# Optimization experiments

Hardware: AMD Instinct MI355X
Metric: run time of the kernel (lower is better)

## Reference

```python
import jax, jax.numpy as jnp
from jax import lax
import numpy as np

D_MODEL = 1024
BATCH = 8
SEQ = 2048
DEPTH = 4
DEC_BATCH = 128
DEC_SEQ = 4
PAST_LEN = 16384

N_AB_LAYERS = (DEPTH + 1) // 2
N_C_LAYERS = DEPTH // 2
H_A = 8
N_A = 64
C_A = H_A * N_A
W_LORA = 64
A_LORA = 64
G_LORA = 128
A_SHIFT_COLS = 3 * C_A + W_LORA + A_LORA + G_LORA
RWKV_GN_EPS = 64e-5
H_B = 4
DK_B = 128
DV_B = 128
C_B = H_B * DV_B
RET_CHUNK = 128
ROPE_THETA = 10000.0
RET_GN_EPS = 1e-5
AB_COLS = A_SHIFT_COLS + 2 * H_B * DK_B + 2 * C_B
H_C = 8
DK_C = 128
DV_C = 128
C_C = H_C * DV_C
CONV_W = 4
GDN_CHUNK = 64
N_QKV_C = 2 * H_C * DK_C + C_C
C_COLS = N_QKV_C + 2 * H_C + C_C
D_FF = 2816
LN_EPS = 1e-5
DEEPNORM_ALPHA = (2 * DEPTH) ** 0.25
DEEPNORM_BETA = (8 * DEPTH) ** -0.25


def layer_norm(x, g, b):
    xf = x.astype(jnp.float32)
    xc = xf - jnp.mean(xf, -1, keepdims=True)
    var = jnp.mean(xc * xc, -1, keepdims=True)
    return xc * lax.rsqrt(var + LN_EPS) * g + b


def group_norm(x, g, b, eps):
    xf = x.astype(jnp.float32)
    xc = xf - jnp.mean(xf, -1, keepdims=True)
    var = jnp.mean(xc * xc, -1, keepdims=True)
    shp = x.shape[-2:]
    return xc * lax.rsqrt(var + eps) * g.reshape(shp) + b.reshape(shp)


def l2_normalize(x):
    xf = x.astype(jnp.float32)
    return xf * lax.rsqrt(jnp.maximum(jnp.sum(xf * xf, -1, keepdims=True), 1e-12))


def swiglu(x, wg, wu, wd):
    return (jax.nn.silu(x @ wg) * (x @ wu)) @ wd


def rotary(x, pos):
    half = x.shape[-1] // 2
    inv_freq = 1.0 / (ROPE_THETA ** jnp.linspace(0.0, 1.0, half, dtype=jnp.float32))
    ang = pos[:, None] * inv_freq[None, :]
    cos = jnp.cos(ang)[None, :, None, :]
    sin = jnp.sin(ang)[None, :, None, :]
    x1, x2 = x[..., :half], x[..., half:]
    return jnp.concatenate([x1 * cos - x2 * sin, x2 * cos + x1 * sin], -1)


def retention_log_gamma():
    return jnp.log(1.0 - jnp.exp2(-5.0 - jnp.arange(H_B, dtype=jnp.float32)))


def rwkv7_recurrence(r, decay, k, v, kk, a, S0):
    def step(S, inp):
        r_t, w_t, k_t, v_t, kk_t, a_t = inp
        sk = jnp.einsum('bhvk,bhk->bhv', S, kk_t)
        S = (S * w_t[:, :, None, :] - sk[..., None] * (kk_t * a_t)[:, :, None, :]
             + v_t[..., None] * k_t[:, :, None, :])
        return S, jnp.einsum('bhvk,bhk->bhv', S, r_t)
    xs = tuple(jnp.moveaxis(t.astype(jnp.float32), 1, 0) for t in (r, decay, k, v, kk, a))
    S, o = lax.scan(step, S0.astype(jnp.float32), xs)
    return jnp.moveaxis(o, 0, 1), S


def retention_chunked(q, k, v, S0):
    Bn, L, H, DK = q.shape
    DV = v.shape[-1]
    C = RET_CHUNK if L % RET_CHUNK == 0 else L
    n = L // C
    blk = lambda t: t.astype(jnp.float32).reshape(Bn, n, C, H, t.shape[-1]).transpose(1, 0, 3, 2, 4)
    q, k, v = blk(q), blk(k), blk(v)
    lg = retention_log_gamma()
    idx = jnp.arange(C, dtype=jnp.float32)
    rel = idx[:, None] - idx[None, :]
    causal = rel >= 0
    dmat = jnp.where(causal, jnp.exp(jnp.where(causal, rel, 0.0)[None] * lg[:, None, None]), 0.0)
    xi = jnp.exp((idx[None, :] + 1.0) * lg[:, None])[..., None]
    zeta = jnp.exp((C - 1.0 - idx[None, :]) * lg[:, None])[..., None]
    g_chunk = jnp.exp(C * lg)[:, None, None]
    inner = (jnp.einsum('nbhid,nbhjd->nbhij', q, k) * dmat) @ v
    kz = k * zeta

    def step(S, inp):
        q_c, kz_c, v_c = inp
        o = (q_c @ S) * xi
        S = g_chunk * S + jnp.swapaxes(kz_c, -1, -2) @ v_c
        return S, o
    S, cross = lax.scan(step, S0.astype(jnp.float32), (q, kz, v))
    o = (inner + cross).transpose(1, 0, 3, 2, 4).reshape(Bn, L, H, DV)
    return o, S


def gated_delta_chunked(q, k, v, g, beta, S0):
    Bn, L, H, DK = q.shape
    DV = v.shape[-1]
    C = GDN_CHUNK if L % GDN_CHUNK == 0 else L
    n = L // C
    blk4 = lambda t: t.astype(jnp.float32).reshape(Bn, n, C, H, t.shape[-1]).transpose(1, 0, 3, 2, 4)
    blk3 = lambda t: t.astype(jnp.float32).reshape(Bn, n, C, H).transpose(1, 0, 3, 2)
    q = blk4(q) * DK ** -0.5
    k, v = blk4(k), blk4(v)
    g, beta = blk3(g), blk3(beta)
    gc = jnp.cumsum(g, -1)
    idx = jnp.arange(C)
    incl = idx[:, None] >= idx[None, :]
    strict = idx[:, None] > idx[None, :]
    diff = gc[..., :, None] - gc[..., None, :]
    dmat = jnp.where(incl, jnp.exp(jnp.where(incl, diff, 0.0)), 0.0)
    kb = k * beta[..., None]
    A = jnp.where(strict, jnp.einsum('nbhid,nbhjd->nbhij', kb, k) * dmat, 0.0)
    eye = jnp.eye(C, dtype=jnp.float32)
    T = lax.linalg.triangular_solve(A + eye, jnp.broadcast_to(eye, A.shape),
                                    left_side=True, lower=True, unit_diagonal=True)
    u = T @ (v * beta[..., None])
    w = T @ (kb * jnp.exp(gc)[..., None])
    qk = jnp.einsum('nbhid,nbhjd->nbhij', q, k) * dmat
    qg = q * jnp.exp(gc)[..., None]
    kd = k * jnp.exp(gc[..., -1:] - gc)[..., None]
    g_last = jnp.exp(gc[..., -1])[..., None, None]

    def step(S, inp):
        u_c, w_c, qk_c, qg_c, kd_c, gl_c = inp
        v_new = u_c - w_c @ S
        o = qg_c @ S + qk_c @ v_new
        S = gl_c * S + jnp.swapaxes(kd_c, -1, -2) @ v_new
        return S, o
    S, o = lax.scan(step, S0.astype(jnp.float32), (u, w, qk, qg, kd, g_last))
    return o.transpose(1, 0, 3, 2, 4).reshape(Bn, L, H, DV), S


def ab_mixer(h, pos, shift_prev, S_rwkv0, S_ret0, p, i):
    Bn, L, _ = h.shape
    z = (h @ p['ab_w_in'][i]).astype(jnp.float32)
    za, zb = z[..., :A_SHIFT_COLS], z[..., A_SHIFT_COLS:]
    za_prev = jnp.concatenate([shift_prev.astype(jnp.float32)[:, None, :], za[:, :-1]], axis=1)
    zs = za + (za_prev - za) * p['rwkv_mu'][i]
    r, k, v, wd, ad, gd = jnp.split(
        zs, (C_A, 2 * C_A, 3 * C_A, 3 * C_A + W_LORA, 3 * C_A + W_LORA + A_LORA), axis=-1)
    w_log = -jax.nn.softplus(-(p['rwkv_w0'][i] + jnp.tanh(wd) @ p['rwkv_w2'][i])) - 0.5
    decay = jnp.exp(-jnp.exp(w_log))
    a = jax.nn.sigmoid(p['rwkv_a0'][i] + ad @ p['rwkv_a2'][i])
    gate = jax.nn.sigmoid(gd) @ p['rwkv_g2'][i]
    split_a = lambda t: t.reshape(Bn, L, H_A, N_A)
    kk = l2_normalize(split_a(k * p['rwkv_k_k'][i]))
    k = k * (1.0 + (a - 1.0) * p['rwkv_k_a'][i])
    r_h, k_h, v_h, a_h = split_a(r), split_a(k), split_a(v), split_a(a)
    o_a, S_rwkv = rwkv7_recurrence(r_h, split_a(decay), k_h, v_h, kk, a_h, S_rwkv0)
    o_a = (group_norm(o_a, p['rwkv_gn_g'][i], p['rwkv_gn_b'][i], RWKV_GN_EPS)
           + jnp.sum(r_h * k_h * p['rwkv_r_k'][i], -1, keepdims=True) * v_h)
    o_a = o_a.reshape(Bn, L, C_A) * gate
    qr, kr, vr, gr = jnp.split(zb, (H_B * DK_B, 2 * H_B * DK_B, 2 * H_B * DK_B + C_B), axis=-1)
    qr = rotary(qr.reshape(Bn, L, H_B, DK_B), pos)
    kr = rotary(kr.reshape(Bn, L, H_B, DK_B), pos) * DK_B ** -0.5
    o_b, S_ret = retention_chunked(qr, kr, vr.reshape(Bn, L, H_B, DV_B), S_ret0)
    o_b = group_norm(o_b, p['ret_gn_g'][i], p['ret_gn_b'][i], RET_GN_EPS).reshape(Bn, L, C_B) * jax.nn.silu(gr)
    out = jnp.concatenate([o_a, o_b], -1) @ p['ab_w_out'][i]
    return out, za[:, -1], S_rwkv, S_ret


def gdn_mixer(h, conv_prev, S0, p, i):
    Bn, L, _ = h.shape
    z = (h @ p['gdn_w_in'][i]).astype(jnp.float32)
    qkv, b_in, a_in, zg = jnp.split(z, (N_QKV_C, N_QKV_C + H_C, N_QKV_C + 2 * H_C), axis=-1)
    xp = jnp.concatenate([conv_prev.astype(jnp.float32), qkv], axis=1)
    cw = p['gdn_conv_w'][i]
    conv = xp[:, 0:L] * cw[0]
    for j in range(1, CONV_W):
        conv = conv + xp[:, j:j + L] * cw[j]
    qkv = jax.nn.silu(conv)
    q, k, v = jnp.split(qkv, (H_C * DK_C, 2 * H_C * DK_C), axis=-1)
    q = l2_normalize(q.reshape(Bn, L, H_C, DK_C))
    k = l2_normalize(k.reshape(Bn, L, H_C, DK_C))
    v = v.reshape(Bn, L, H_C, DV_C)
    beta = jax.nn.sigmoid(b_in)
    g = -jnp.exp(p['gdn_A_log'][i]) * jax.nn.softplus(a_in + p['gdn_dt_bias'][i])
    o, S = gated_delta_chunked(q, k, v, g, beta, S0)
    o = (o * lax.rsqrt(jnp.mean(o * o, -1, keepdims=True) + 1e-6) * p['gdn_norm_g'][i]
         * jax.nn.silu(zg.reshape(Bn, L, H_C, DV_C)))
    return o.reshape(Bn, L, C_C) @ p['gdn_w_out'][i], xp[:, L:], S


def trunk(x, pos0, states, p):
    st_shift, st_rwkv, st_ret, st_conv, st_gdn = states
    pos = pos0 + jnp.arange(x.shape[1], dtype=jnp.float32)
    new_shift, new_rwkv, new_ret, new_conv, new_gdn = [], [], [], [], []
    h = x
    for l in range(DEPTH):
        i = l // 2
        f = swiglu(h, p['ffn_w_gate'][l, 0], p['ffn_w_up'][l, 0], p['ffn_w_down'][l, 0])
        h = layer_norm(DEEPNORM_ALPHA * h + 0.5 * f, p['ln_g'][l, 0], p['ln_b'][l, 0])
        if l % 2 == 0:
            m, s_sh, s_rw, s_rt = ab_mixer(h, pos, st_shift[i], st_rwkv[i], st_ret[i], p, i)
# ... rest of the reference not shown
```

## Files before the change

kernel.hip:

```cpp
#include <hip/hip_runtime.h>
#include <hip/hip_cooperative_groups.h>
#include <cstdio>
#include <cstdint>
namespace cg = cooperative_groups;
__device__ __forceinline__ int mk_ltid() { int t = threadIdx.x; asm volatile("" : "+v"(t)); return t; }
__device__ __forceinline__ int mk_lbid() { int t = blockIdx.x; asm volatile("" : "+s"(t)); return t; }
namespace pg8 {
#define PG8_LAS __attribute__((address_space(3)))
typedef unsigned short bf16_t;
typedef short bf16x8 __attribute__((ext_vector_type(8)));
typedef float f32x4 __attribute__((ext_vector_type(4)));
typedef unsigned u32x4 __attribute__((ext_vector_type(4)));
constexpr int BM = 256, BK = 64, HALF = 128, HTB = HALF * BK * 2  , STAGE_BYTES = 8 * HTB, NXCD = 8, WGM = 8;

__host__ __device__ __forceinline__ int lds_byte(int r, int c) { const int st = (r >> 4) * 2 + (c >> 5), rr = r & 15, cc = c & 31, ob = rr * 64 + cc * 2; return st * 1024 + (ob ^ (((ob >> 9) & 1) << 5)); }
__host__ __device__ __forceinline__ void stage_rc(int b, int& R, int& C) { const int st = b / 1024, sb = b % 1024, swz = sb ^ (((sb >> 9) & 1) << 5); R = (st >> 1) * 16 + swz / 64; C = (st & 1) * 32 + (swz % 64) / 2; }
__host__ __device__ __forceinline__ int perm32(int rho) { const int n = rho >> 4, i = rho & 15; return 8 * (i >> 2) + 4 * n + (i & 3); }

struct Unit { int pm, pn; };
struct Gemm { const bf16_t* A; const bf16_t* Bt; int M, N, K; };

struct StaticOrder {
    int nM, nN, nwg, G, c;
    __host__ __device__ void init(int M, int N, int G_, int c_) { nM = M / BM; nN = N / BM; nwg = nM * nN; G = G_; c = c_; }
// ... 86 lines not shown
            PG8_BAR; PG8_WAIT_L(0); PG8_MMA(1, 0, At, B0); PG8_BAR; PG8_SCHED;
            PG8_STAGE(PG8_SB(0, 1), b2 + hstep, voffB);
            PG8_WAIT_V(6); PG8_BAR; PG8_MMA(1, 1, At, B1); PG8_BAR;
            PG8_LDB(B0, 1, 0); PG8_SCHED; PG8_LDA(At, 1, 0); PG8_STAGE(PG8_SA(0, 1), a2 + hstep, voffA);
            PG8_WAIT_L(8); PG8_BAR; PG8_WAIT_L(0); PG8_MMA(0, 0, At, B0); PG8_BAR; PG8_SCHED;
            PG8_LDB(B1, 1, 1); PG8_STAGE(PG8_SB(1, 0), b3, voffB);
            PG8_BAR; PG8_WAIT_L(0); PG8_MMA(0, 1, At, B1); PG8_BAR;
            PG8_LDA(At, 1, 1); PG8_STAGE(PG8_SA(1, 0), a3, voffA);
            PG8_BAR; PG8_WAIT_L(0); PG8_MMA(1, 0, At, B0); PG8_BAR; PG8_SCHED;
            PG8_STAGE(PG8_SB(1, 1), b3 + hstep, voffB);
            PG8_WAIT_V(6); PG8_BAR; PG8_MMA(1, 1, At, B1); PG8_BAR;
            }
        }
        if constexpr (ALIGN_EPI) { if (wr == 0) PG8_BAR; }
        if constexpr (!Epi::AFTER_DRAIN) { E(acc, cur, wr, wc, fr, fq); S.done(cur); }
        if (!has_next) break;
#pragma unroll
        for (int a = 0; a < 2; ++a)
#pragma unroll
            for (int b = 0; b < 2; ++b)
#pragma unroll
                for (int m = 0; m < 4; ++m)
#pragma unroll
                    for (int n = 0; n < 2; ++n) acc[a][b][m][n] = (f32x4){0.f, 0.f, 0.f, 0.f};
        cur = nxt; cA = nA; cB = nB; ++ui;
        if constexpr (ALIGN_EPI) { if (wr == 1) PG8_BAR; }
    }
    PG8_WAIT_V(0);
    if constexpr (!ALIGN_EPI) { if (wr == 0) PG8_BAR; }
    PG8_BAR;
    if constexpr (Epi::AFTER_DRAIN) { E.fused(acc, cur, wr, wc, fr, fq, lds, wid, lane); S.done(cur); }
#undef PG8_SA
#undef PG8_SB
#undef PG8_STAGE
#undef PG8_LDA
#undef PG8_LDB
#undef PG8_MMA
#undef PG8_WAIT_V
#undef PG8_WAIT_L
#undef PG8_BAR
#undef PG8_SCHED
}
}

namespace mk {
using pg8::bf16_t; using pg8::bf16x8; using pg8::f32x4; using pg8::Unit;
typedef unsigned u32x4 __attribute__((ext_vector_type(4)));
typedef unsigned u32x2 __attribute__((ext_vector_type(2)));

constexpr int M = 16896, MP = 16384, D = 1024, FF = 2816;
constexpr int AB_N = 3840, GD_N = 4352, GD_NREAL = 4112;
constexpr float ALPHA = 1.6817928305074290f;
constexpr int LDS_BYTES = 163840;

constexpr size_t O_PSHIFT = 17301504, O_PRWKV = 17330176, O_PRET = 17854464, O_PCONV = 18903040, O_PGDN = 19050496;
constexpr size_t O_SSHIFT = 21147648, O_SRWKV = 21606400, O_SRET = 29995008, O_SCONV = 46772224, O_SGDN = 49131520;

constexpr size_t WS_WGU = 0;
constexpr size_t WS_WD = WS_WGU + 2ull * 5632 * 1024 * 2;
constexpr size_t WS_WIN = WS_WD + 2ull * 1024 * 2816 * 2;
constexpr size_t WS_WOUT = WS_WIN + 4352ull * 1024 * 2;
constexpr size_t WS_W2T = WS_WOUT + 1024ull * 1024 * 2;
constexpr size_t WS_A2T = WS_W2T + 65536;
constexpr size_t WS_G2T = WS_A2T + 65536;
constexpr size_t WS_X = WS_G2T + 131072;
constexpr size_t WS_HB = WS_X + (size_t)M * 1024 * 4;
constexpr size_t WS_S = WS_HB + (size_t)M * 1024 * 2;
constexpr size_t WS_HID = WS_S;
constexpr size_t WS_OMIX = WS_S;
constexpr size_t WS_ZB = WS_OMIX + (size_t)M * 1024 * 2;
constexpr size_t WS_OPS = WS_ZB + (size_t)M * AB_N * 2;
constexpr size_t WS_GATE = WS_OPS + (size_t)M * 3072 * 4;
constexpr size_t WS_ORAW = WS_GATE + (size_t)M * 512 * 4;
constexpr size_t WS_BONUS = WS_ORAW + (size_t)M * 512 * 4;
constexpr size_t WS_RQ = WS_BONUS + (size_t)M * 8 * 4;
constexpr size_t WS_RK = WS_RQ + (size_t)M * 512 * 2;
constexpr size_t WS_AB_END = WS_RK + (size_t)M * 512 * 2;
constexpr size_t WS_CH = WS_ZB + (size_t)M * GD_N * 2;
constexpr size_t CH_U = 0, CH_W = 32768, CH_QG = 49152, CH_QK = 65536, CH_KDT = 73728, CH_BYTES = 90112;
constexpr int N_CH = 2048 + 1024;
constexpr size_t WS_GL = WS_CH + (size_t)N_CH * CH_BYTES;
constexpr size_t WS_GD_END = WS_GL + N_CH * 4;
constexpr size_t WS_BAR = ((WS_AB_END > WS_GD_END ? WS_AB_END : WS_GD_END) + 255) / 256 * 256;
constexpr size_t WS_NEED = WS_BAR + 16384;

struct Params { const float* in[33]; float* out; unsigned char* ws; };

__device__ __forceinline__ float bf2f(bf16_t h) { return __uint_as_float(((unsigned)h) << 16); }
__device__ __forceinline__ unsigned pk2(float lo, float hi) { unsigned r; asm volatile("v_cvt_pk_bf16_f32 %0, %1, %2" : "=v"(r) : "v"(lo), "v"(hi)); return r; }
__device__ __forceinline__ bf16_t f2bf(float x) { return (bf16_t)(pk2(x, 0.f) & 0xffffu); }
__device__ __forceinline__ float sigm(float x) { return __builtin_amdgcn_rcpf(1.f + __expf(-x)); }
__device__ __forceinline__ float silu(float x) { return x * __builtin_amdgcn_rcpf(1.f + __expf(-x)); }
__device__ __forceinline__ float dppf(float v, const int ctrl_sel) {
    int x = __builtin_bit_cast(int, v), y;
    if (ctrl_sel == 0) y = __builtin_amdgcn_update_dpp(0, x, 0xB1, 0xF, 0xF, true);
    else if (ctrl_sel == 1) y = __builtin_amdgcn_update_dpp(0, x, 0x4E, 0xF, 0xF, true);
    else if (ctrl_sel == 2) y = __builtin_amdgcn_update_dpp(0, x, 0x141, 0xF, 0xF, true);
    else y = __builtin_amdgcn_update_dpp(0, x, 0x140, 0xF, 0xF, true);
    return __builtin_bit_cast(float, y);
}
__device__ __forceinline__ float row16_sum(float v) { v += dppf(v, 0); v += dppf(v, 1); v += dppf(v, 2); v += dppf(v, 3); return v; }
__device__ __forceinline__ float wave_sum(float v) {
#pragma unroll
    for (int o = 1; o < 64; o <<= 1) v += __shfl_xor(v, o);
    return v;
}
#define XB_XCNT(j)  (256  + 64 * (j))
#define XB_XSUB(j)  (1280 + 64 * (j))
#define XB_XGEN(j)  (2304 + 64 * (j))
#define XB_TOP      3328
#define XB_TOPGEN   3392
#define XCD_BAR_WORDS 3456
__device__ __forceinline__ unsigned xb_ld(unsigned* p)              { return __hip_atomic_load(p, __ATOMIC_RELAXED, __HIP_MEMORY_SCOPE_AGENT); }
__device__ __forceinline__ unsigned xb_add(unsigned* p, unsigned v) { return __hip_atomic_fetch_add(p, v, __ATOMIC_RELAXED, __HIP_MEMORY_SCOPE_AGENT); }
__device__ __forceinline__ unsigned xb_xcc_id() { return (unsigned)__builtin_amdgcn_s_getreg((3 << 11) | 20) & 0xFu; }
__device__ __forceinline__ void gbar(unsigned* bar, volatile unsigned* st) {
    asm volatile("s_waitcnt vmcnt(0)" ::: "memory");
    __syncthreads();
    if (mk_ltid() == 0) {
        __builtin_amdgcn_s_waitcnt(0);
        const unsigned x = xb_xcc_id();
        unsigned nloc = st[0], nx = st[1];
        if (nloc == 0u) {
            const unsigned G = gridDim.x;
            unsigned sum, cnt, mine;
            for (;;) {
                sum = 0u; cnt = 0u; mine = 0u;
#pragma unroll
                for (unsigned j = 0; j < 16; ++j) { const unsigned c = xb_ld(&bar[XB_XCNT(j)]); sum += c; cnt += (c > 0u) ? 1u : 0u; mine = (j == x) ? c : mine; }
                if (sum == G) break;
                __builtin_amdgcn_s_sleep(1);
            }
            nloc = mine > 0u ? mine : 1u; nx = cnt > 0u ? cnt : 1u; st[0] = nloc; st[1] = nx;
        }
        const unsigned old = xb_add(&bar[XB_XSUB(x)], 1u);
        const unsigned gen = old / nloc;
        if (old + 1u == (gen + 1u) * nloc) {
            __builtin_amdgcn_fence(__ATOMIC_RELEASE, "agent");
            asm volatile("s_waitcnt vmcnt(0)" ::: "memory");
            const unsigned og = xb_add(&bar[XB_TOP], 1u);
            const unsigned tg = og / nx;
            if (og + 1u == (tg + 1u) * nx) xb_add(&bar[XB_TOPGEN], 1u);
            else while (xb_ld(&bar[XB_TOPGEN]) == tg) __builtin_amdgcn_s_sleep(1);
            __builtin_amdgcn_fence(__ATOMIC_ACQUIRE, "agent");
            xb_add(&bar[XB_XGEN(x)], 1u);
            asm volatile("s_waitcnt vmcnt(0)" ::: "memory");
        } else {
            while (xb_ld(&bar[XB_XGEN(x)]) == gen) __builtin_amdgcn_s_sleep(1);
            __builtin_amdgcn_fence(__ATOMIC_ACQUIRE, "agent");
            asm volatile("s_waitcnt vmcnt(0)" ::: "memory");
        }
    }
    __syncthreads();
}
__device__ __forceinline__ void seq_info(int s, int& row0, int& L) { if (s < 8) { row0 = s * 2048; L = 2048; } else { row0 = MP + (s - 8) * 4; L = 4; } }

struct EpiSwiglu { static constexpr bool PERM = true, AFTER_DRAIN = false; bf16_t* O;
    __device__ __forceinline__ void operator()(const f32x4 (&acc)[2][2][4][2], const Unit& u, int wr, int wc, int fr, int fq) const {
        const int row0 = u.pm * 256 + wr * 64 + fr, col0 = u.pn * 128 + wc * 32 + 8 * fq;
#pragma unroll
        for (int ai = 0; ai < 2; ++ai)
#pragma unroll
            for (int m = 0; m < 4; ++m) {
                bf16_t* rp = O + (size_t)(row0 + ai * 128 + m * 16) * FF + col0;
                const f32x4 g0 = acc[ai][0][m][0], g1 = acc[ai][0][m][1], u0 = acc[ai][1][m][0], u1 = acc[ai][1][m][1];
                u32x4 w;
                w.x = pk2(silu(g0[0]) * u0[0], silu(g0[1]) * u0[1]); w.y = pk2(silu(g0[2]) * u0[2], silu(g0[3]) * u0[3]);
// ... 713 lines not shown
            ss = row16_sum(ss);
            const float rn = rsqrtf(fmaxf(ss, 1e-12f));
            *(f32x4*)base = a * rn; *(f32x4*)(base + 4) = b * rn;
        }
    }
    __syncthreads();
#pragma unroll 1
    for (int rp_ = 0; rp_ < REP_G_MFMA; ++rp_)
#pragma unroll
    for (int tl = 0; tl < 2; ++tl) {
        const int tile = 2 * w + tl, mi = tile >> 2, ni = tile & 3;
        f32x4 akk = (f32x4){0.f, 0.f, 0.f, 0.f}, aqk = akk;
        if (mi * 16 < nvalid) {
#pragma unroll 8
            for (int k0 = 0; k0 < 128; k0 += 4) {
                const float ka = ks[(mi * 16 + r) * LD + k0 + q], kb = ks[(ni * 16 + r) * LD + k0 + q], qa = qs[(mi * 16 + r) * LD + k0 + q];
                akk = __builtin_amdgcn_mfma_f32_16x16x4f32(ka, kb, akk, 0, 0, 0);
                aqk = __builtin_amdgcn_mfma_f32_16x16x4f32(qa, kb, aqk, 0, 0, 0);
            }
        }
#pragma unroll
        for (int j = 0; j < 4; ++j) { const int ii = mi * 16 + q * 4 + j, jj = ni * 16 + r;
            const float dm = (ii >= jj) ? __expf(gcs[ii] - gcs[jj]) : 0.f;
            const float aij = (ii > jj) ? bes[ii] * akk[j] * dm : 0.f;
            As[ii * ALD + jj] = aij; AT[jj * ALD + ii] = aij;
            if (mi * 16 < nvalid) QK[ii * 64 + jj] = f2bf(aqk[j] * 0.08838834764831845f * dm); }
    }
    __syncthreads();
#pragma unroll 1
    for (int rp_ = 0; rp_ < REP_G_QG; ++rp_)
    {
        const float gl = gcs[63];
        const int nrow = (nvalid == 64) ? 64 : 16;
        for (int idx = tid; idx < nrow * 128; idx += 512) { const int t = idx >> 7, d = idx & 127;
            QG[idx] = f2bf(qs[t * LD + d] * 0.08838834764831845f * __expf(gcs[t])); }
        if (nvalid == 64) {
            for (int idx = tid; idx < 64 * 128; idx += 512) { const int d = idx >> 6, t = idx & 63;
                KDT[idx] = f2bf(ks[t * LD + d] * __expf(gl - gcs[t])); }
        } else {
            for (int idx = tid; idx < 16 * 128; idx += 512) { const int d = idx >> 4, t = idx & 15;
                KDT[d * 64 + t] = f2bf(ks[t * LD + d] * __expf(gl - gcs[t])); }
        }
        if (tid == 0) ((float*)(p.ws + WS_GL))[gdn_item_index(s, h, c)] = __expf(gl);
    }
    __syncthreads();
    for (int idx = tid; idx < 64 * 128; idx += 512) { const int t = idx >> 7, d = idx & 127; const float be = bes[t];
        vs[t * LD + d] *= be; ks[t * LD + d] *= be * __expf(gcs[t]); }
    __syncthreads();
    const int nblk = (nvalid + 15) >> 4;
#pragma unroll 1
    for (int blk = 0; blk < 4; ++blk) {
        if (blk >= nblk) continue;
        if (blk > 0) {
#pragma unroll
            for (int tl = 0; tl < 2; ++tl) {
                const int nt = 2 * w + tl; float* bb = (nt < 8 ? vs : ks) + (nt & 7) * 16 + r;
                f32x4 acc = (f32x4){0.f, 0.f, 0.f, 0.f};
                const float* ap = As + (blk * 16 + r) * ALD + q;
                for (int k0 = 0; k0 < blk * 16; k0 += 4)
                    acc = __builtin_amdgcn_mfma_f32_16x16x4f32(ap[k0], bb[(k0 + q) * LD], acc, 0, 0, 0);
#pragma unroll
                for (int j = 0; j < 4; ++j) bb[(blk * 16 + q * 4 + j) * LD] -= acc[j];
            }
            __syncthreads();
        }
        if (tid < 256) {
            const int col = tid & 127; const bool isu = tid < 128;
            float* buf = (isu ? vs : ks) + col;
            float acc[16];
#pragma unroll
            for (int e = 0; e < 16; ++e) acc[e] = buf[(blk * 16 + e) * LD];
#pragma unroll
            for (int e = 1; e < 16; ++e) {
#pragma unroll
                for (int f = 0; f < e; ++f) acc[e] -= As[(blk * 16 + e) * ALD + blk * 16 + f] * acc[f];
            }
#pragma unroll
            for (int e = 0; e < 16; ++e) { const int ii = blk * 16 + e; buf[ii * LD] = acc[e];
                if (isu) U[ii * 128 + col] = acc[e]; else Wd[ii * 128 + col] = f2bf(acc[e]); }
        }
        __syncthreads();
    }
    if (pfv == 0x7fc3u) gcs[0] = 1.f;
}

__device__ __forceinline__ void phase_gdn_chunk(const Params& p, int i, unsigned char* smem) {
    for (int it = mk_lbid(); it < N_CH; it += gridDim.x) {
        int s, h, c;
        if (it < 2048) { s = it >> 8; h = (it >> 5) & 7; c = it & 31; } else { const int k = it - 2048; s = 8 + (k >> 3); h = k & 7; c = 0; }
        const int nit = it + gridDim.x; int pf_row = -1, pf_h = 0;
        if (nit < 2048) { pf_row = (nit >> 8) * 2048 + (nit & 31) * 64; pf_h = (nit >> 5) & 7; }
        gdn_chunk_item(p, i, s, h, c, pf_row, pf_h, smem);
    }
    const bf16_t* ZB = (const bf16_t*)(p.ws + WS_ZB);
    const int gt = mk_lbid() * 512 + mk_ltid(), GT = gridDim.x * 512;
    for (int idx = gt; idx < 136 * 3 * 3072; idx += GT) {
        const int s = idx / (3 * 3072), rem = idx % (3 * 3072), j = rem / 3072, zc = rem % 3072;
        int row0, L; seq_info(s, row0, L);
        const float v = bf2f(ZB[(size_t)(row0 + L - 3 + j) * GD_N + zc]);
        if (s < 8) p.out[O_PCONV + (((size_t)i * 8 + s) * 3 + j) * 3072 + zc] = v;
        else p.out[O_SCONV + (((size_t)i * 128 + (s - 8)) * 3 + j) * 3072 + zc] = v;
    }
}

__device__ __forceinline__ void gdn_scan_item(const Params& p, int i, int s, int h, unsigned char* smem) {
    const int tid = mk_ltid(), lane = tid & 63, w = __builtin_amdgcn_readfirstlane(tid >> 6);
    const int r = lane & 15, q = lane >> 4;
    int row0, L; seq_info(s, row0, L);
    const int nch = (s < 8) ? 32 : 1;
    const bf16_t* ZB = (const bf16_t*)(p.ws + WS_ZB); bf16_t* OMIX = (bf16_t*)(p.ws + WS_OMIX);
    const float* GL = (const float*)(p.ws + WS_GL);
    const float* ng = p.in[31] + i * 128;
    constexpr int LD = 136, VLD = 72, ULD = 132;
    bf16_t* SB = (bf16_t*)smem;
    bf16_t* VN = (bf16_t*)(smem + 34816);
    float* red = (float*)(smem + 53248);
    bf16_t* WL = (bf16_t*)(smem + 53760);
    bf16_t* QGL = (bf16_t*)(smem + 71168);
    bf16_t* QKL = (bf16_t*)(smem + 88576);
    bf16_t* KDL = (bf16_t*)(smem + 97792);
    float* UL = (float*)(smem + 116224);
    f32x4 ST[8];
#pragma unroll
    for (int nt = 0; nt < 8; ++nt) ST[nt] = (f32x4){0.f, 0.f, 0.f, 0.f};
    if (s >= 8) {
        const float* S0 = p.in[6] + (((size_t)i * 128 + (s - 8)) * 8 + h) * 16384;
#pragma unroll
        for (int nt = 0; nt < 8; ++nt) ST[nt] = *(const f32x4*)(S0 + (size_t)(nt * 16 + r) * 128 + 16 * w + q * 4);
    }
    const int mt = w & 3, nh = w >> 2;
    u32x4 pw[2], pq[2], pk, pd[2]; f32x4 pu[4]; float pgl;
    const bool smp = (s >= 8);
#define GDN_PREFETCH(cc) do { const int item_ = gdn_item_index(s, h, (cc)); const unsigned char* rec_ = p.ws + WS_CH + (size_t)item_ * CH_BYTES; \
        const u32x4 z4_ = (u32x4){0u, 0u, 0u, 0u}; \
        _Pragma("unroll") for (int k_ = 0; k_ < 2; ++k_) { const int idx_ = tid + k_ * 512; \
            pw[k_] = (smp && (idx_ >> 4) >= 16) ? z4_ : *(const u32x4*)((const bf16_t*)(rec_ + CH_W) + (idx_ >> 4) * 128 + (idx_ & 15) * 8); \
            pq[k_] = (smp && (idx_ >> 4) >= 16) ? z4_ : *(const u32x4*)((const bf16_t*)(rec_ + CH_QG) + (idx_ >> 4) * 128 + (idx_ & 15) * 8); \
            pd[k_] = (smp && (idx_ & 7) >= 2) ? z4_ : *(const u32x4*)((const bf16_t*)(rec_ + CH_KDT) + (idx_ >> 3) * 64 + (idx_ & 7) * 8); } \
        pk = (smp && (tid >> 3) >= 16) ? z4_ : *(const u32x4*)((const bf16_t*)(rec_ + CH_QK) + (tid >> 3) * 64 + (tid & 7) * 8); \
        _Pragma("unroll") for (int k_ = 0; k_ < 4; ++k_) { const int idx_ = tid + k_ * 512; \
            pu[k_] = (smp && (idx_ >> 5) >= 16) ? (f32x4){0.f, 0.f, 0.f, 0.f} : *(const f32x4*)((const float*)(rec_ + CH_U) + (idx_ >> 5) * 128 + (idx_ & 31) * 4); } \
        pgl = GL[item_]; } while (0)
    GDN_PREFETCH(0);
    for (int c = 0; c < nch; ++c) {
        const float glast = pgl;
        const int rb = row0 + c * 64; const int nvalid = (L - c * 64) < 64 ? (L - c * 64) : 64;
#pragma unroll
        for (int k = 0; k < 2; ++k) { const int idx = tid + k * 512;
            *(u32x4*)(WL + (idx >> 4) * LD + (idx & 15) * 8) = pw[k]; *(u32x4*)(QGL + (idx >> 4) * LD + (idx & 15) * 8) = pq[k];
            *(u32x4*)(KDL + (idx >> 3) * VLD + (idx & 7) * 8) = pd[k]; }
        *(u32x4*)(QKL + (tid >> 3) * VLD + (tid & 7) * 8) = pk;
#pragma unroll
        for (int k = 0; k < 4; ++k) { const int idx = tid + k * 512; *(f32x4*)(UL + (idx >> 5) * ULD + (idx & 31) * 4) = pu[k]; }
#pragma unroll
        for (int nt = 0; nt < 8; ++nt)
#pragma unroll
            for (int j = 0; j < 4; ++j) SB[(16 * w + q * 4 + j) * LD + nt * 16 + r] = f2bf(ST[nt][j]);
        __syncthreads();
        if (c + 1 < nch) GDN_PREFETCH(c + 1);
        bf16_t zgr[4][4];
#pragma unroll
        for (int j = 0; j < 4; ++j) { const int tk = mt * 16 + q * 4 + j; const size_t row = (size_t)(rb + (tk < nvalid ? tk : 0));
#pragma unroll
            for (int n4 = 0; n4 < 4; ++n4) zgr[j][n4] = ZB[row * GD_N + 3088 + h * 128 + (nh * 4 + n4) * 16 + r]; }
        f32x4 aws[4], aqg[4];
#pragma unroll
        for (int n4 = 0; n4 < 4; ++n4) { aws[n4] = (f32x4){0.f, 0.f, 0.f, 0.f}; aqg[n4] = aws[n4]; }
#pragma unroll
        for (int ks = 0; ks < 4; ++ks) {
            const bf16x8 fw = *(const bf16x8*)(WL + (mt * 16 + r) * LD + ks * 32 + q * 8);
            const bf16x8 fq = *(const bf16x8*)(QGL + (mt * 16 + r) * LD + ks * 32 + q * 8);
#pragma unroll
            for (int n4 = 0; n4 < 4; ++n4) {
                const bf16x8 bs = *(const bf16x8*)(SB + ((nh * 4 + n4) * 16 + r) * LD + ks * 32 + q * 8);
                aws[n4] = __builtin_amdgcn_mfma_f32_16x16x32_bf16(fw, bs, aws[n4], 0, 0, 0);
                aqg[n4] = __builtin_amdgcn_mfma_f32_16x16x32_bf16(fq, bs, aqg[n4], 0, 0, 0);
            }
        }
#pragma unroll
        for (int n4 = 0; n4 < 4; ++n4) {
            const int dv = (nh * 4 + n4) * 16 + r;
            float vn[4];
#pragma unroll
            for (int j = 0; j < 4; ++j) vn[j] = UL[(mt * 16 + q * 4 + j) * ULD + dv] - aws[n4][j];
            u32x2 o; o.x = pk2(vn[0], vn[1]); o.y = pk2(vn[2], vn[3]);
            *(u32x2*)(VN + dv * VLD + mt * 16 + q * 4) = o;
        }
        __syncthreads();
#pragma unroll
        for (int ks = 0; ks < 2; ++ks) {
            const bf16x8 fk = *(const bf16x8*)(QKL + (mt * 16 + r) * VLD + ks * 32 + q * 8);
#pragma unroll
            for (int n4 = 0; n4 < 4; ++n4) {
                const bf16x8 bv = *(const bf16x8*)(VN + ((nh * 4 + n4) * 16 + r) * VLD + ks * 32 + q * 8);
                aqg[n4] = __builtin_amdgcn_mfma_f32_16x16x32_bf16(fk, bv, aqg[n4], 0, 0, 0);
            }
        }
        {
            float ssq[4];
#pragma unroll
            for (int j = 0; j < 4; ++j) { float a = 0.f;
#pragma unroll
                for (int n4 = 0; n4 < 4; ++n4) a += aqg[n4][j] * aqg[n4][j];
                ssq[j] = row16_sum(a); }
            if (r == 0) {
#pragma unroll
                for (int j = 0; j < 4; ++j) red[(mt * 16 + q * 4 + j) * 2 + nh] = ssq[j];
            }
        }
#pragma unroll
        for (int nt = 0; nt < 8; ++nt) ST[nt] = ST[nt] * glast;
#pragma unroll
        for (int ks = 0; ks < 2; ++ks) {
            const bf16x8 av = *(const bf16x8*)(VN + (16 * w + r) * VLD + ks * 32 + q * 8);
#pragma unroll
            for (int nt = 0; nt < 8; ++nt) {
                const bf16x8 bk = *(const bf16x8*)(KDL + (nt * 16 + r) * VLD + ks * 32 + q * 8);
                ST[nt] = __builtin_amdgcn_mfma_f32_16x16x32_bf16(av, bk, ST[nt], 0, 0, 0);
            }
        }
        __syncthreads();
#pragma unroll
        for (int j = 0; j < 4; ++j) {
            const int tk = mt * 16 + q * 4 + j;
            if (tk < nvalid) {
                const float rs = rsqrtf((red[tk * 2] + red[tk * 2 + 1]) * (1.f / 128.f) + 1e-6f);
                const size_t row = (size_t)(rb + tk);
#pragma unroll
                for (int n4 = 0; n4 < 4; ++n4) { const int dv = (nh * 4 + n4) * 16 + r;
                    OMIX[row * 1024 + h * 128 + dv] = f2bf(aqg[n4][j] * rs * ng[dv] * silu(bf2f(zgr[j][n4]))); }
            }
        }
    }
#undef GDN_PREFETCH
    float* so = (s < 8) ? p.out + O_PGDN + (((size_t)i * 8 + s) * 8 + h) * 16384 : p.out + O_SGDN + (((size_t)i * 128 + (s - 8)) * 8 + h) * 16384;
#pragma unroll
    for (int nt = 0; nt < 8; ++nt) *(f32x4*)(so + (size_t)(nt * 16 + r) * 128 + 16 * w + q * 4) = ST[nt];
    __syncthreads();
}

__device__ __forceinline__ void phase_gdn_scan(const Params& p, int i, int l, unsigned char* smem) {
    const int bid = mk_lbid(), G = gridDim.x; const int wv = mk_ltid() >> 6;
    if (G == 256) {
        if (bid < 64) gdn_scan_item(p, i, bid >> 3, bid & 7, smem);
        else {
            for (int it = bid - 64; it < 128 * 8; it += 192) gdn_scan_item(p, i, 8 + (it >> 3), it & 7, smem);
            convert_ffn_ahead(p, l, (bid - 64) * 8 + wv, 192 * 8, smem);
        }
    } else {
        for (int it = bid; it < 136 * 8; it += G) { const int s = it >> 3, h = it & 7; gdn_scan_item(p, i, s, h, smem); }
        convert_ffn_ahead(p, l, bid * 8 + wv, G * 8, smem);
    }
}

__global__ void __launch_bounds__(512, 2) mega(Params p) {
    extern __shared__ __attribute__((aligned(16))) unsigned char lds[];
    cg::grid_group grid = cg::this_grid();
    constexpr int NPH = 1 + 4 * 12;
    unsigned* bar = (unsigned*)(p.ws + WS_BAR);
    volatile unsigned* bst = (volatile unsigned*)(lds + LDS_BYTES - 16);
    if (mk_ltid() == 0) { bst[0] = 0u; bst[1] = 0u; }
    if (mk_lbid() == 0) for (int u = mk_ltid(); u < XCD_BAR_WORDS; u += 512) __hip_atomic_store(bar + u, 0u, __ATOMIC_RELAXED, __HIP_MEMORY_SCOPE_AGENT);
    __syncthreads();
#pragma unroll 1
    for (int ph = 0; ph < NPH; ++ph) {
        int l = (ph == 0) ? 0 : (ph - 1) / 12, k = (ph == 0) ? -1 : (ph - 1) % 12;
        asm volatile("" : "+s"(l), "+s"(k));
        const int i = l >> 1; const bool ab = (l & 1) == 0;
        if (k == 6 && !ab) continue;
        unsigned char* ws = p.ws; asm volatile("" : "+s"(ws));
        unsigned char* smem = (unsigned char*)lds;
        PG8_LAS unsigned char* ldsp = (PG8_LAS unsigned char*)lds;
        const int G = gridDim.x, cu = mk_lbid();
#ifndef REPMASK
#define REPMASK 0
#endif
#ifndef REPAB
#define REPAB 3
#endif
        const int nrep = (((REPMASK >> (k + 1)) & 1) && ((REPAB >> (l & 1)) & 1)) ? 2 : 1;
#pragma unroll 1
        for (int rep = 0; rep < nrep; ++rep) {
        if (rep) grid.sync();
        if (k == -1) phase_start(p, smem);
        else if (k == 0 || k == 9) {
            const int j = (k == 9);
            pg8::Gemm g{(const bf16_t*)(ws + WS_HB), (const bf16_t*)(ws + WS_WGU) + (size_t)j * 5632 * 1024, M, 5632, D};
            pg8::StaticOrder S; S.init(g.M, g.N, G, cu); EpiSwiglu E{(bf16_t*)(ws + WS_HID)};
            pg8::gemm_phase<EpiSwiglu, pg8::StaticOrder, true, true>(ldsp, g, S, E);
        } else if (k == 1 || k == 10 || k == 7) {
            const int j = (k == 10);
            pg8::Gemm g{(const bf16_t*)(ws + (k == 7 ? WS_OMIX : WS_HID)), k == 7 ? (const bf16_t*)(ws + WS_WOUT) : (const bf16_t*)(ws + WS_WD) + (size_t)j * 1024 * 2816, MP, D, k == 7 ? D : FF};
            pg8::StaticOrder S; S.init(g.M, g.N, G, cu); EpiResid E{(bf16_t*)(ws + WS_X), (const bf16_t*)(ws + WS_HB), k == 7 ? 1.0f : 0.5f};
            pg8::gemm_phase<EpiResid, pg8::StaticOrder, true, true>(ldsp, g, S, E);
            small_resid_gemm(g.A, g.Bt, g.K, E.X, E.H, E.scale, smem);
        } else if (k == 2 || k == 8 || k == 11) {
            phase_ln(p, l, k == 2 ? 0 : (k == 8 ? 1 : 2), (l == 3 && k == 11));
            if (k == 11 && l < 3) convert_items(p, l + 1, 4, mk_lbid() * 8 + (mk_ltid() >> 6), gridDim.x * 8, smem);
        } else if (k == 3) {
            pg8::Gemm g{(const bf16_t*)(ws + WS_HB), (const bf16_t*)(ws + WS_WIN), M, ab ? AB_N : GD_N, D};
            pg8::StaticOrder S; S.init(g.M, g.N, G, cu); EpiZ E{(bf16_t*)(ws + WS_ZB), g.N};
            pg8::gemm_phase<EpiZ, pg8::StaticOrder, true, true>(ldsp, g, S, E);
        } else if (k == 4) { if (ab) phase_ab_prep(p, i, smem); else phase_gdn_chunk(p, i, smem); }
        else if (k == 5) { if (ab) phase_ab_core(p, i, l, smem); else phase_gdn_scan(p, i, l, smem); }
        else if (k == 6) phase_ab_post(p, i);
        }
        if (ph + 1 < NPH) { if (ph == 0) { grid.sync(); if (mk_ltid() == 0) (void)xb_add(&bar[XB_XCNT(xb_xcc_id())], 1u); } else gbar(bar, bst); }
#ifdef REPSYNC
        if (ph > 0) { gbar(bar, bst); gbar(bar, bst); }
#endif
    }
}
}

extern "C" void kernel_launch(void* const* d_in, const int* in_sizes, int n_in, void* d_out, int out_size, void* d_ws, size_t ws_size, hipStream_t stream) {
    static int grid_blocks = 0;
    if (grid_blocks == 0) {
        if (n_in != 33 || ws_size < mk::WS_NEED) { fprintf(stderr, "kernel_launch: need 33 inputs and %zu bytes of workspace; got %d, %zu\n", (size_t)mk::WS_NEED, n_in, ws_size); grid_blocks = -1; return; }
        int dev = 0, cus = 0, per_cu = 0;
        hipGetDevice(&dev);
        hipDeviceGetAttribute(&cus, hipDeviceAttributeMultiprocessorCount, dev);
        if (hipFuncSetAttribute((const void*)mk::mega, hipFuncAttributeMaxDynamicSharedMemorySize, mk::LDS_BYTES) != hipSuccess) { fprintf(stderr, "kernel_launch: hipFuncSetAttribute failed\n"); grid_blocks = -1; return; }
        if (hipOccupancyMaxActiveBlocksPerMultiprocessor(&per_cu, (const void*)mk::mega, 512, mk::LDS_BYTES) != hipSuccess || per_cu < 1) { fprintf(stderr, "kernel_launch: occupancy query failed (%d)\n", per_cu); (void)hipGetLastError(); per_cu = 1; }
        grid_blocks = cus * 1;
        fprintf(stderr, "kernel_launch: grid %d (cus %d, per_cu %d)\n", grid_blocks, cus, per_cu);
    }
    if (grid_blocks < 0) return;
    mk::Params prm{};
    for (int k = 0; k < 33; ++k) prm.in[k] = (const float*)d_in[k];
    prm.out = (float*)d_out; prm.ws = (unsigned char*)d_ws;
    void* args[] = {&prm};
    hipError_t e = hipLaunchCooperativeKernel((const void*)mk::mega, dim3(grid_blocks), dim3(512), args, mk::LDS_BYTES, stream);
    if (e != hipSuccess) fprintf(stderr, "cooperative launch failed: %s (grid %d)\n", hipGetErrorString(e), grid_blocks);
}
```

Before: 5.861 ms.

## Overlap late GDN chunk preprocessing with the scan phase using per-chunk flags

When the grid has 256 blocks, the chunk phase now only preprocesses the first GDN_LATE chunks of each prompt sequence/head. The remaining chunks, along with the decode items' chunk work, move into the scan phase, where the 192 non-scan blocks compute them. Each finished late chunk publishes a per-(sequence, head, chunk) flag tagged with the layer, and the 64 prompt-scan blocks spin on that flag before prefetching it. This shortens the chunk phase and hides the tail work behind the serial prompt scan, at the cost of spin-waiting, extra fences and a larger control region to zero.

```diff
diff --git a/kernel.hip b/kernel.hip
--- a/kernel.hip
+++ b/kernel.hip
@@ -192,7 +192,10 @@
 constexpr size_t WS_GL = WS_CH + (size_t)N_CH * CH_BYTES;
 constexpr size_t WS_GD_END = WS_GL + N_CH * 4;
 constexpr size_t WS_BAR = ((WS_AB_END > WS_GD_END ? WS_AB_END : WS_GD_END) + 255) / 256 * 256;
-constexpr size_t WS_NEED = WS_BAR + 16384;
+constexpr size_t WS_FLAGS = WS_BAR + 16384;
+constexpr int CTL_WORDS = (16384 + 8192) / 4;
+constexpr size_t WS_NEED = WS_FLAGS + 8192;
+constexpr int GDN_LATE = 28;
 
 struct Params { const float* in[33]; float* out; unsigned char* ws; };
 
@@ -1072,9 +1075,19 @@
         __syncthreads();
     }
     if (pfv == 0x7fc3u) gcs[0] = 1.f;
+    asm volatile("s_waitcnt vmcnt(0)" ::: "memory");
+    __syncthreads();
 }
 
 __device__ __forceinline__ void phase_gdn_chunk(const Params& p, int i, unsigned char* smem) {
+    if (gridDim.x == 256) {
+        for (int it = mk_lbid(); it < 64 * GDN_LATE; it += 256) {
+            const int s = it / (8 * GDN_LATE), rem = it % (8 * GDN_LATE), h = rem / GDN_LATE, c = rem % GDN_LATE;
+            const int nit = it + 256; int pf_row = -1, pf_h = 0;
+            if (nit < 64 * GDN_LATE) { const int rem2 = nit % (8 * GDN_LATE); pf_row = (nit / (8 * GDN_LATE)) * 2048 + (rem2 % GDN_LATE) * 64; pf_h = rem2 / GDN_LATE; }
+            gdn_chunk_item(p, i, s, h, c, pf_row, pf_h, smem);
+        }
+    } else
     for (int it = mk_lbid(); it < N_CH; it += gridDim.x) {
         int s, h, c;
         if (it < 2048) { s = it >> 8; h = (it >> 5) & 7; c = it & 31; } else { const int k = it - 2048; s = 8 + (k >> 3); h = k & 7; c = 0; }
@@ -1093,7 +1106,7 @@
     }
 }
 
-__device__ __forceinline__ void gdn_scan_item(const Params& p, int i, int s, int h, unsigned char* smem) {
+__device__ __forceinline__ void gdn_scan_item(const Params& p, int i, int s, int h, unsigned* flags, unsigned tag, unsigned char* smem) {
     const int tid = mk_ltid(), lane = tid & 63, w = __builtin_amdgcn_readfirstlane(tid >> 6);
     const int r = lane & 15, q = lane >> 4;
     int row0, L; seq_info(s, row0, L);
@@ -1131,6 +1144,10 @@
         _Pragma("unroll") for (int k_ = 0; k_ < 4; ++k_) { const int idx_ = tid + k_ * 512; \
             pu[k_] = (smp && (idx_ >> 5) >= 16) ? (f32x4){0.f, 0.f, 0.f, 0.f} : *(const f32x4*)((const float*)(rec_ + CH_U) + (idx_ >> 5) * 128 + (idx_ & 31) * 4); } \
         pgl = GL[item_]; } while (0)
+#define GDN_WAIT(cc) do { if (flags && (cc) >= GDN_LATE) { if (tid == 0) { unsigned* f_ = flags + (s * 8 + h) * 32 + (cc); \
+        while (__hip_atomic_load(f_, __ATOMIC_RELAXED, __HIP_MEMORY_SCOPE_AGENT) != tag) __builtin_amdgcn_s_sleep(2); \
+        __builtin_amdgcn_fence(__ATOMIC_ACQUIRE, "agent"); asm volatile("s_waitcnt vmcnt(0)" ::: "memory"); } \
+        __syncthreads(); } } while (0)
     GDN_PREFETCH(0);
     for (int c = 0; c < nch; ++c) {
         const float glast = pgl;
@@ -1147,7 +1164,7 @@
 #pragma unroll
             for (int j = 0; j < 4; ++j) SB[(16 * w + q * 4 + j) * LD + nt * 16 + r] = f2bf(ST[nt][j]);
         __syncthreads();
-        if (c + 1 < nch) GDN_PREFETCH(c + 1);
+        if (c + 1 < nch) { GDN_WAIT(c + 1); GDN_PREFETCH(c + 1); }
         bf16_t zgr[4][4];
 #pragma unroll
         for (int j = 0; j < 4; ++j) { const int tk = mt * 16 + q * 4 + j; const size_t row = (size_t)(rb + (tk < nvalid ? tk : 0));
@@ -1223,6 +1240,7 @@
         }
     }
 #undef GDN_PREFETCH
+#undef GDN_WAIT
     float* so = (s < 8) ? p.out + O_PGDN + (((size_t)i * 8 + s) * 8 + h) * 16384 : p.out + O_SGDN + (((size_t)i * 128 + (s - 8)) * 8 + h) * 16384;
 #pragma unroll
     for (int nt = 0; nt < 8; ++nt) *(f32x4*)(so + (size_t)(nt * 16 + r) * 128 + 16 * w + q * 4) = ST[nt];
@@ -1232,13 +1250,20 @@
 __device__ __forceinline__ void phase_gdn_scan(const Params& p, int i, int l, unsigned char* smem) {
     const int bid = mk_lbid(), G = gridDim.x; const int wv = mk_ltid() >> 6;
     if (G == 256) {
-        if (bid < 64) gdn_scan_item(p, i, bid >> 3, bid & 7, smem);
+        unsigned* flags = (unsigned*)(p.ws + WS_FLAGS); const unsigned tag = (unsigned)(i + 1);
+        if (bid < 64) gdn_scan_item(p, i, bid >> 3, bid & 7, flags, tag, smem);
         else {
-            for (int it = bid - 64; it < 128 * 8; it += 192) gdn_scan_item(p, i, 8 + (it >> 3), it & 7, smem);
+            for (int j = bid - 64; j < 64 * (32 - GDN_LATE); j += 192) {
+                const int c = GDN_LATE + (j >> 6), sh = j & 63;
+                gdn_chunk_item(p, i, sh >> 3, sh & 7, c, -1, 0, smem);
+                if (mk_ltid() == 0) { __builtin_amdgcn_fence(__ATOMIC_RELEASE, "agent"); asm volatile("s_waitcnt vmcnt(0)" ::: "memory");
+                    __hip_atomic_store(&flags[sh * 32 + c], tag, __ATOMIC_RELAXED, __HIP_MEMORY_SCOPE_AGENT); }
+            }
+            for (int it = bid - 64; it < 128 * 8; it += 192) { gdn_chunk_item(p, i, 8 + (it >> 3), it & 7, 0, -1, 0, smem); gdn_scan_item(p, i, 8 + (it >> 3), it & 7, nullptr, 0u, smem); }
             convert_ffn_ahead(p, l, (bid - 64) * 8 + wv, 192 * 8, smem);
         }
     } else {
-        for (int it = bid; it < 136 * 8; it += G) { const int s = it >> 3, h = it & 7; gdn_scan_item(p, i, s, h, smem); }
+        for (int it = bid; it < 136 * 8; it += G) { const int s = it >> 3, h = it & 7; gdn_scan_item(p, i, s, h, nullptr, 0u, smem); }
         convert_ffn_ahead(p, l, bid * 8 + wv, G * 8, smem);
     }
 }
@@ -1250,7 +1275,7 @@
     unsigned* bar = (unsigned*)(p.ws + WS_BAR);
     volatile unsigned* bst = (volatile unsigned*)(lds + LDS_BYTES - 16);
     if (mk_ltid() == 0) { bst[0] = 0u; bst[1] = 0u; }
-    if (mk_lbid() == 0) for (int u = mk_ltid(); u < XCD_BAR_WORDS; u += 512) __hip_atomic_store(bar + u, 0u, __ATOMIC_RELAXED, __HIP_MEMORY_SCOPE_AGENT);
+    if (mk_lbid() == 0) for (int u = mk_ltid(); u < CTL_WORDS; u += 512) __hip_atomic_store(bar + u, 0u, __ATOMIC_RELAXED, __HIP_MEMORY_SCOPE_AGENT);
     __syncthreads();
 #pragma unroll 1
     for (int ph = 0; ph < NPH; ++ph) {
```

Result: faster. 5.680 ms (-3.1%).
